# Kernel optimization log

Measured on AMD Instinct MI355X. Metric: run time of the kernel, lower is better.

## Reference

```python
import jax, jax.numpy as jnp
from jax import lax
import numpy as np

D_MODEL = 1024
BATCH = 4
SEQ = 4096
DEPTH = 2

GRID_W = 64
CTX_LEN = 256
HEAD_DIM = 64
ROPE_BASE = 10000.0
EPS = 1e-6
NEG = -1e30
A_Q_HEADS = D_MODEL // (2 * HEAD_DIM)
A_KV_HEADS = 2
WINDOW = 128
BLOCK = 128
B_DV = 128
B_DK = 64
B_HEADS = D_MODEL // (2 * B_DV)
GATE_RANK = 16
GATE_TAU = 16.0
GLA_CHUNK = 64
C_HEADS = D_MODEL // HEAD_DIM
NA_ROWS = 8
NA_COLS = 16
NA_QCOLS = 16
NA_KCOLS = 32
D_FF = -(-8 * D_MODEL // (3 * 256)) * 256

A_Q = A_Q_HEADS * HEAD_DIM
A_KV = A_KV_HEADS * HEAD_DIM
B_QK = B_HEADS * B_DK
B_V = B_HEADS * B_DV
AB_SIZES = (A_Q, A_KV, A_KV, B_QK, B_QK, B_V, B_V, GATE_RANK, GATE_RANK)
AB_SPLITS = [int(s) for s in np.cumsum(AB_SIZES)[:-1]]
AB_IN = int(sum(AB_SIZES))
AB_OUT = A_Q + B_V
N_EVEN = (DEPTH + 1) // 2
N_ODD = DEPTH // 2


def rms_norm(x, g):
    xf = x.astype(jnp.float32)
    y = xf * lax.rsqrt(jnp.mean(xf * xf, axis=-1, keepdims=True) + EPS)
    return (y * g.astype(jnp.float32)).astype(x.dtype)


def to_heads(t, n):
    b, s, _ = t.shape
    return t.reshape(b, s, n, -1).transpose(0, 2, 1, 3)


def from_heads(t):
    b, n, s, d = t.shape
    return t.transpose(0, 2, 1, 3).reshape(b, s, n * d)


def axial_angles(T):
    nf = HEAD_DIM // 4
    inv = ROPE_BASE ** (-jnp.arange(nf, dtype=jnp.float32) / nf)
    t = jnp.arange(T)
    row = (t // GRID_W).astype(jnp.float32)
    col = (t % GRID_W).astype(jnp.float32)
    return row[:, None] * inv[None, :], col[:, None] * inv[None, :]


def rope_2d(t, ang_r, ang_c):
    half = t.shape[-1] // 2
    def rot(u, ang):
        u1, u2 = jnp.split(u, 2, axis=-1)
        cos = jnp.cos(ang).astype(u.dtype)
        sin = jnp.sin(ang).astype(u.dtype)
        return jnp.concatenate([u1 * cos - u2 * sin, u2 * cos + u1 * sin], axis=-1)
    return jnp.concatenate([rot(t[..., :half], ang_r), rot(t[..., half:], ang_c)], axis=-1)


def window_attention(q, k, v, qc, kc, vc, sink, need_ctx):
    b, hq, T, dh = q.shape
    hkv = k.shape[1]
    g = hq // hkv
    nb = T // BLOCK
    scale = dh ** -0.5
    qb = q.reshape(b, hkv, g, nb, BLOCK, dh)

    def band(t):
        tp = jnp.pad(t, ((0, 0), (0, 0), (BLOCK, BLOCK), (0, 0))).reshape(b, hkv, nb + 2, BLOCK, dh)
        return jnp.concatenate([tp[:, :, :-2], tp[:, :, 1:-1], tp[:, :, 2:]], axis=3)

    kb, vb = band(k), band(v)
    s_loc = jnp.einsum('bhgnqd,bhnkd->bhgnqk', qb, kb).astype(jnp.float32) * scale
    qpos = jnp.arange(nb)[:, None] * BLOCK + jnp.arange(BLOCK)[None, :]
    kpos = (jnp.arange(nb)[:, None] - 1) * BLOCK + jnp.arange(3 * BLOCK)[None, :]
    valid = ((jnp.abs(qpos[:, :, None] - kpos[:, None, :]) <= WINDOW)
             & (kpos >= 0)[:, None, :] & (kpos < T)[:, None, :])
    s_loc = jnp.where(valid, s_loc, NEG)
    s_ctx = jnp.einsum('bhgnqd,bhld->bhgnql', qb, kc).astype(jnp.float32) * scale
    sink_f = sink.astype(jnp.float32).reshape(1, hkv, g, 1, 1, 1)
    sink_l = jnp.broadcast_to(sink_f, s_loc.shape[:-1] + (1,))
    p = jax.nn.softmax(jnp.concatenate([s_loc, s_ctx, sink_l], axis=-1), axis=-1)
    nk = 3 * BLOCK
    L = kc.shape[2]
    o = (jnp.einsum('bhgnqk,bhnkd->bhgnqd', p[..., :nk].astype(v.dtype), vb)
         + jnp.einsum('bhgnql,bhld->bhgnqd', p[..., nk:nk + L].astype(v.dtype), vc))
    o = o.reshape(b, hq, T, dh)
    oc = None
    if need_ctx:
        qcb = qc.reshape(b, hkv, g, L, dh)
        sc = jnp.einsum('bhgqd,bhkd->bhgqk', qcb, kc).astype(jnp.float32) * scale
        sink_c = jnp.broadcast_to(sink.astype(jnp.float32).reshape(1, hkv, g, 1, 1), sc.shape[:-1] + (1,))
        pc = jax.nn.softmax(jnp.concatenate([sc, sink_c], axis=-1), axis=-1)
        oc = jnp.einsum('bhgqk,bhkd->bhgqd', pc[..., :L].astype(vc.dtype), vc).reshape(b, hq, L, dh)
    return o, oc


def gla_chunked(q, k, v, log_a, s0):
    b, h, T, dk = q.shape
    dv = v.shape[-1]
    n = T // GLA_CHUNK
    r = lambda t: t.reshape(b, h, n, GLA_CHUNK, t.shape[-1])
    q, k, v, la = r(q), r(k), r(v), r(log_a)
    cum = jnp.cumsum(la, axis=3)
    cum_last = cum[:, :, :, -1:, :]
    qg = q * jnp.exp(cum)
    kg = k * jnp.exp(-cum)
    kd = k * jnp.exp(cum_last - cum)
    causal = jnp.tril(jnp.ones((GLA_CHUNK, GLA_CHUNK), dtype=bool))
    att = jnp.where(causal, jnp.einsum('bhncd,bhnsd->bhncs', qg, kg), 0.0)
    o = jnp.einsum('bhncs,bhnsv->bhncv', att, v)
    ds = jnp.einsum('bhncd,bhncv->bhndv', kd, v)
    decay = jnp.exp(cum_last[:, :, :, 0, :])

    def step(s, inp):
        dcy, d = inp
        return dcy[..., None] * s + d, s

    s_fin, s_in = lax.scan(step, s0, (jnp.moveaxis(decay, 2, 0), jnp.moveaxis(ds, 2, 0)))
    s_in = jnp.moveaxis(s_in, 0, 2)
    o = o + jnp.einsum('bhncd,bhndv->bhncv', qg, s_in)
    return o.reshape(b, h, T, dv), s_fin


def gla_final_state(k, v, log_a):
    cum = jnp.cumsum(log_a, axis=2)
    kd = k * jnp.exp(cum[:, :, -1:, :] - cum)
    return jnp.einsum('bhtd,bhtv->bhdv', kd, v)


def bidir_gla(q, k, v, lf, lb, qc, kc, vc, lfc, lbc, need_ctx):
    flip = lambda t: t[:, :, ::-1]
    b, h, _, dk = q.shape
    dv = v.shape[-1]
    oc = None
    if need_ctx:
        zero = jnp.zeros((b, h, dk, dv), jnp.float32)
        oc_f, sc_f = gla_chunked(qc, kc, vc, lfc, zero)
        oc_b, sc_b = gla_chunked(flip(qc), flip(kc), flip(vc), flip(lbc), zero)
        oc = oc_f + flip(oc_b)
    else:
        sc_f = gla_final_state(kc, vc, lfc)
        sc_b = gla_final_state(flip(kc), flip(vc), flip(lbc))
    o_f, _ = gla_chunked(q, k, v, lf, sc_f)
    o_b, _ = gla_chunked(flip(q), flip(k), flip(v), flip(lb), sc_b)
    return o_f + flip(o_b), oc


def parallel_window_gla(hl, hc, w_in, w_out, sink, gf_w, gf_b, gb_w, gb_b, norm_g, ang_r, ang_c, need_ctx):
    def project(h):
        aq, ak, av, bq, bk, bv, bo, rf, rb = jnp.split(h @ w_in, AB_SPLITS, axis=-1)
        log_f = jax.nn.log_sigmoid((rf @ gf_w + gf_b).astype(jnp.float32)) / GATE_TAU
        log_b = jax.nn.log_sigmoid((rb @ gb_w + gb_b).astype(jnp.float32)) / GATE_TAU
        a = (to_heads(aq, A_Q_HEADS), to_heads(ak, A_KV_HEADS), to_heads(av, A_KV_HEADS))
        g = (to_heads(bq, B_HEADS).astype(jnp.float32) * B_DK ** -0.5,
             to_heads(bk, B_HEADS).astype(jnp.float32),
             to_heads(bv, B_HEADS).astype(jnp.float32),
             to_heads(log_f, B_HEADS), to_heads(log_b, B_HEADS))
        return a, g, bo

    (aq, ak, av), (bq, bk, bv, lf, lb), bo = project(hl)
    (aqc, akc, avc), (bqc, bkc, bvc, lfc, lbc), boc = project(hc)
    aq = rope_2d(aq, ang_r, ang_c)
    ak = rope_2d(ak, ang_r, ang_c)
    oa, oac = window_attention(aq, ak, av, aqc, akc, avc, sink, need_ctx)
    ob, obc = bidir_gla(bq, bk, bv, lf, lb, bqc, bkc, bvc, lfc, lbc, need_ctx)

    def gla_out(o, og):
        o = o * lax.rsqrt(jnp.mean(o * o, axis=-1, keepdims=True) + EPS)
        o = o * norm_g.astype(jnp.float32).reshape(B_HEADS, 1, B_DV)
        return from_heads(o).astype(og.dtype) * jax.nn.silu(og)

    yl = jnp.concatenate([from_heads(oa), gla_out(ob, bo)], axis=-1) @ w_out
    yc = None
    if need_ctx:
        yc = jnp.concatenate([from_heads(oac), gla_out(obc, boc)], axis=-1) @ w_out
    return yl, yc


def neighbourhood_attention(q, k, v, kc, vc, rel_bias):
    b, h, T, dh = q.shape
    rows = T // GRID_W
    kh = min(NA_ROWS, rows)
    scale = dh ** -0.5
    n_seg = GRID_W // NA_QCOLS
    kg = k.reshape(b, h, rows, GRID_W, dh)
    vg = v.reshape(b, h, rows, GRID_W, dh)
    qcol = np.arange(GRID_W).reshape(n_seg, NA_QCOLS)
    cs = np.clip(qcol - NA_COLS // 2, 0, GRID_W - NA_COLS)
    seg_start = np.clip(np.arange(n_seg) * NA_QCOLS - NA_COLS // 2, 0, GRID_W - NA_KCOLS)
    keycol = seg_start[:, None] + np.arange(NA_KCOLS)[None, :]
    col_ok = (keycol[:, None, :] >= cs[:, :, None]) & (keycol[:, None, :] < cs[:, :, None] + NA_COLS)
    col_off = np.clip(keycol[:, None, :] - qcol[:, :, None] + NA_COLS - 1, 0, 2 * NA_COLS - 2)
    bias_cols = rel_bias.astype(jnp.float32)[:, :, col_off]
    col_ok = jnp.asarray(col_ok)[:, :, None, :]

    def row_block(args):
        r, q_row = args
        rs = jnp.clip(r - kh // 2, 0, rows - kh)
        k_seg = lax.dynamic_slice_in_dim(kg, rs, kh, axis=2)[:, :, :, keycol]
        v_seg = lax.dynamic_slice_in_dim(vg, rs, kh, axis=2)[:, :, :, keycol]
        q_seg = q_row.reshape(b, h, n_seg, NA_QCOLS, dh)
        s = jnp.einsum('bhjqd,bhrjkd->bhjqrk', q_seg, k_seg).astype(jnp.float32) * scale
        row_off = rs + jnp.arange(kh) - r + NA_ROWS - 1
        bias = bias_cols[:, row_off].transpose(0, 2, 3, 1, 4)
        s = jnp.where(col_ok, s + bias[None], NEG)
        s_loc = s.reshape(b, h, n_seg, NA_QCOLS, kh * NA_KCOLS)
        s_ctx = jnp.einsum('bhjqd,bhld->bhjql', q_seg, kc).astype(jnp.float32) * scale
        p = jax.nn.softmax(jnp.concatenate([s_loc, s_ctx], axis=-1), axis=-1)
        nloc = kh * NA_KCOLS
        p_loc = p[..., :nloc].reshape(b, h, n_seg, NA_QCOLS, kh, NA_KCOLS).astype(v.dtype)
        o = (jnp.einsum('bhjqrk,bhrjkd->bhjqd', p_loc, v_seg)
             + jnp.einsum('bhjql,bhld->bhjqd', p[..., nloc:].astype(vc.dtype), vc))
        return o.reshape(b, h, GRID_W, dh)

    q_rows = jnp.moveaxis(q.reshape(b, h, rows, GRID_W, dh), 2, 0)
    out = lax.map(row_block, (jnp.arange(rows), q_rows))
    return jnp.moveaxis(out, 0, 2).reshape(b, h, T, dh)


def neighbourhood_mixer(hl, hc, w_in, w_out, rel_bias, need_ctx):
    q, k, v = [to_heads(t, C_HEADS) for t in jnp.split(hl @ w_in, 3, axis=-1)]
    qc, kc, vc = [to_heads(t, C_HEADS) for t in jnp.split(hc @ w_in, 3, axis=-1)]
    yl = from_heads(neighbourhood_attention(q, k, v, kc, vc, rel_bias)) @ w_out
    yc = None
    if need_ctx:
        sc = jnp.einsum('bhqd,bhkd->bhqk', qc, kc).astype(jnp.float32) * HEAD_DIM ** -0.5
        pc = jax.nn.softmax(sc, axis=-1).astype(vc.dtype)
        yc = from_heads(jnp.einsum('bhqk,bhkd->bhqd', pc, vc)) @ w_out
    return yl, yc
# ... rest of the reference not shown
```

## Files before the change

kernel.hip:

```cpp
#include <hip/hip_runtime.h>
#include <hip/hip_cooperative_groups.h>
#include <cstdio>
#include <cstdint>
namespace cg = cooperative_groups;
namespace pg8 {
#define PG8_LAS __attribute__((address_space(3)))
typedef unsigned short bf16_t;
typedef short bf16x8 __attribute__((ext_vector_type(8)));
typedef float f32x4 __attribute__((ext_vector_type(4)));
typedef unsigned u32x4 __attribute__((ext_vector_type(4)));
constexpr int BM = 256, BK = 64, HALF = 128, HTB = HALF * BK * 2  , STAGE_BYTES = 8 * HTB, NXCD = 8, WGM = 8;

__host__ __device__ __forceinline__ int lds_byte(int r, int c) { const int st = (r >> 4) * 2 + (c >> 5), rr = r & 15, cc = c & 31, ob = rr * 64 + cc * 2; return st * 1024 + (ob ^ (((ob >> 9) & 1) << 5)); }
__host__ __device__ __forceinline__ void stage_rc(int b, int& R, int& C) { const int st = b / 1024, sb = b % 1024, swz = sb ^ (((sb >> 9) & 1) << 5); R = (st >> 1) * 16 + swz / 64; C = (st & 1) * 32 + (swz % 64) / 2; }
__host__ __device__ __forceinline__ int perm32(int rho) { const int n = rho >> 4, i = rho & 15; return 8 * (i >> 2) + 4 * n + (i & 3); }

struct Unit { int pm, pn; };
struct Gemm { const bf16_t* A; const bf16_t* Bt; int M, N, K, Kext; };

struct StaticOrder {
    int nM, nN, nwg, G, c;
    __host__ __device__ void init(int M, int N, int G_, int c_) { nM = M / BM; nN = N / BM; nwg = nM * nN; G = G_; c = c_; }
    __host__ __device__ bool next(int i, Unit& u) const {
        const long L = (long)i * G + c; if (L >= nwg) return false;
// ... 419 lines not shown
    return fmaxf(__uint_as_float(r2[0]), __uint_as_float(r2[1]));
}
DI float xsum_quads(float x) {
    unsigned u = __float_as_uint(x);
    auto r = __builtin_amdgcn_permlane16_swap(u, u, false, false);
    u = __float_as_uint(__uint_as_float(r[0]) + __uint_as_float(r[1]));
    auto r2 = __builtin_amdgcn_permlane32_swap(u, u, false, false);
    return __uint_as_float(r2[0]) + __uint_as_float(r2[1]);
}
struct KVFrag { bf16x8 kf[2][2]; bf16x8 vf[4]; };
DI void kv_load(KVFrag& f, const bf16* kp, int kld, const bf16* vp, int vld, int fr, int fq) {
#pragma unroll
    for (int h = 0; h < 2; ++h)
#pragma unroll
        for (int ks = 0; ks < 2; ++ks) f.kf[h][ks] = *(const bf16x8*)(kp + (size_t)((fr >> 2) * 8 + h * 4 + (fr & 3)) * kld + ks * 32 + fq * 8);
#pragma unroll
    for (int nt = 0; nt < 4; ++nt) f.vf[nt] = *(const bf16x8*)(vp + (size_t)(nt * 16 + fr) * vld + fq * 8);
}
template <int MODE>
DI void attn_one(f32x4 (&o)[4], float& mrun, float& lrun, const bf16x8 (&qf)[2], const KVFrag& f, float sc2, int d0, unsigned okmask, const float (&bias)[8]) {
    f32x4 s0 = {0.f, 0.f, 0.f, 0.f}, s1 = {0.f, 0.f, 0.f, 0.f};
    s0 = MFMA16(f.kf[0][0], qf[0], s0); s0 = MFMA16(f.kf[0][1], qf[1], s0);
    s1 = MFMA16(f.kf[1][0], qf[0], s1); s1 = MFMA16(f.kf[1][1], qf[1], s1);
    float sv[8] = {s0[0], s0[1], s0[2], s0[3], s1[0], s1[1], s1[2], s1[3]};
    float mx = -1e30f;
#pragma unroll
    for (int i = 0; i < 8; ++i) {
        float t = sv[i] * sc2;
        if (MODE == 1) { const int dd = d0 - i; t = (dd >= -128 && dd <= 128) ? t : -1e30f; }
        if (MODE == 2) { t = ((okmask >> i) & 1u) ? t + bias[i] : -1e30f; }
        sv[i] = t; mx = fmaxf(mx, t);
    }
    mx = xmax_quads(mx);
    {
        const float mn = fmaxf(mrun, mx), alpha = fast_exp2(mrun - mn);
        lrun *= alpha; mrun = mn;
#pragma unroll
        for (int nt = 0; nt < 4; ++nt) o[nt] = o[nt] * alpha;
    }
    float p[8], ps = 0.f;
#pragma unroll
    for (int i = 0; i < 8; ++i) { p[i] = fast_exp2(sv[i] - mrun); ps += p[i]; }
    lrun += xsum_quads(ps);
    const bf16x8 pf = pack8(p);
#pragma unroll
    for (int nt = 0; nt < 4; ++nt) o[nt] = MFMA16(f.vf[nt], pf, o[nt]);
}
DI void attn_store1(const f32x4 (&o)[4], float lrun, bf16* op, int fq) {
    const float inv = 1.0f / lrun;
#pragma unroll
    for (int nt = 0; nt < 4; ++nt) { u32x2 w; w.x = pk2(o[nt][0] * inv, o[nt][1] * inv); w.y = pk2(o[nt][2] * inv, o[nt][3] * inv);
        *(u32x2*)(op + nt * 16 + fq * 4) = w; }
}

DI void window_attn_tile(const Args& a, int wt, int lane) {
    const bf16* P = (const bf16*)(a.ws + WS_P); const bf16* VtA = (const bf16*)(a.ws + WS_YF); bf16* O = (bf16*)(a.ws + WS_HO);
    const int fr = lane & 15, fq = lane >> 4;
    const bool isctx = wt >= 2048;
    int b, kvh, q0; size_t qrow;
    if (!isctx) { b = wt >> 9; kvh = (wt >> 8) & 1; q0 = (wt & 255) * 16; qrow = (size_t)b * SEQ + q0 + fr; }
    else { const int ct = wt - 2048; b = ct >> 5; kvh = (ct >> 4) & 1; q0 = (ct & 15) * 16; qrow = (size_t)NLAT + b * CTXL + q0 + fr; }
    bf16x8 qf[4][2]; f32x4 o[4][4]; float mrun[4], lrun[4];
#pragma unroll
    for (int g = 0; g < 4; ++g) {
#pragma unroll
        for (int ks = 0; ks < 2; ++ks) qf[g][ks] = *(const bf16x8*)(P + qrow * LDP0 + C_AQ + (kvh * 4 + g) * 64 + ks * 32 + fq * 8);
#pragma unroll
        for (int nt = 0; nt < 4; ++nt) o[g][nt] = (f32x4){0.f, 0.f, 0.f, 0.f};
        mrun[g] = a.in[I_SINK][kvh * 4 + g] * LOG2E; lrun[g] = 1.0f;
    }
    const float sc2 = 0.125f * LOG2E;
    const float nob[8] = {0.f, 0.f, 0.f, 0.f, 0.f, 0.f, 0.f, 0.f};
    const bf16* vbase = VtA + (size_t)((b * 2 + kvh) * 64) * KEYS;
    const bf16* kctx = P + (size_t)(NLAT + b * CTXL) * LDP0 + C_AK + kvh * 64;
    const bf16* kloc = P + (size_t)(b * SEQ) * LDP0 + C_AK + kvh * 64;
    const int tlo = (q0 - 128 > 0 ? q0 - 128 : 0) & ~31, thi = (q0 + 16 + 128 < SEQ) ? q0 + 16 + 128 : SEQ;
    const int ntile = isctx ? 8 : 8 + (thi - tlo + 31) / 32;
#define WIN_LOAD(F, t) do { const int t_ = (t); const int k0_ = t_ < 8 ? t_ * 32 : tlo + (t_ - 8) * 32; \
        kv_load(F, (t_ < 8 ? kctx : kloc) + (size_t)k0_ * LDP0, LDP0, vbase + (t_ < 8 ? SEQ : 0) + k0_, KEYS, fr, fq); } while (0)
#define WIN_PROC(F, t) do { const int t_ = (t); const int d0_ = t_ < 8 ? 0 : q0 + fr - (tlo + (t_ - 8) * 32) - fq * 8; \
        _Pragma("unroll") for (int g = 0; g < 4; ++g) attn_one<1>(o[g], mrun[g], lrun[g], qf[g], F, sc2, d0_, 0u, nob); } while (0)
    KVFrag A, B;
    WIN_LOAD(A, 0);
    for (int t = 0; t < ntile; t += 2) {
        WIN_LOAD(B, (t + 1 < ntile ? t + 1 : ntile - 1));
        WIN_PROC(A, t);
        WIN_LOAD(A, (t + 2 < ntile ? t + 2 : ntile - 1));
        if (t + 1 < ntile) WIN_PROC(B, t + 1);
    }
#undef WIN_LOAD
#undef WIN_PROC
#pragma unroll
    for (int g = 0; g < 4; ++g) attn_store1(o[g], lrun[g], O + qrow * D + (kvh * 4 + g) * 64, fq);
}

template <int NR>
DI void na_attn_group(const Args& a, int gid, int lane, LAS float* btab  ) {
    const bf16* P = (const bf16*)(a.ws + WS_P); const bf16* VtC = (const bf16*)(a.ws + WS_YF); bf16* O = (bf16*)(a.ws + WS_HO);
    const int fr = lane & 15, fq = lane >> 4;
    constexpr int NRG = 64 / NR; const int j = gid & 3, r0 = ((gid >> 2) % NRG) * NR, h = ((gid >> 2) / NRG) & 15, b = (gid >> 2) / (NRG * 16);
    { const float* relb = a.in[I_RELB] + h * 465;
      for (int i = lane; i < 465; i += 64) btab[i] = relb[i] * LOG2E;
      asm volatile("s_waitcnt vmcnt(0) lgkmcnt(0)" ::: "memory"); }
    bf16x8 qf[NR][2]; f32x4 o[NR][4]; float mrun[NR], lrun[NR];
#pragma unroll
    for (int qi = 0; qi < NR; ++qi) { const size_t qrow = (size_t)b * SEQ + (r0 + qi) * 64 + j * 16 + fr;
#pragma unroll
        for (int ks = 0; ks < 2; ++ks) qf[qi][ks] = *(const bf16x8*)(P + qrow * LDP1 + h * 64 + ks * 32 + fq * 8);
#pragma unroll
        for (int nt = 0; nt < 4; ++nt) o[qi][nt] = (f32x4){0.f, 0.f, 0.f, 0.f};
        mrun[qi] = -1e30f; lrun[qi] = 0.f; }
    const float sc2 = 0.125f * LOG2E;
    const float nob[8] = {0.f, 0.f, 0.f, 0.f, 0.f, 0.f, 0.f, 0.f};
    const bf16* vbase = VtC + (size_t)((b * 16 + h) * 64) * KEYS;
    const bf16* kctx = P + (size_t)(NLAT + b * CTXL) * LDP1 + 1024 + h * 64;
    const bf16* kloc = P + (size_t)(b * SEQ) * LDP1 + 1024 + h * 64;
    const int seg_start = j == 0 ? 0 : (j == 1 ? 8 : (j == 2 ? 24 : 32));
    const int qcol = j * 16 + fr; const int cs = qcol - 8 < 0 ? 0 : (qcol - 8 > 48 ? 48 : qcol - 8);
    unsigned okmask = 0u; int coloff[8];
#pragma unroll
    for (int i = 0; i < 8; ++i) { const int keycol = seg_start + fq * 8 + i; if (keycol >= cs && keycol < cs + 16) okmask |= 1u << i;
        int co = keycol - qcol + 15; co = co < 0 ? 0 : (co > 30 ? 30 : co); coloff[i] = co; }
    const int rsa = r0 - 4 < 0 ? 0 : (r0 - 4 > 56 ? 56 : r0 - 4);
    const int rsb = r0 + NR - 1 - 4 < 0 ? 0 : (r0 + NR - 1 - 4 > 56 ? 56 : r0 + NR - 1 - 4);
    const int nloc = rsb + 8 - rsa, ntile = 8 + nloc;
#define NA_LOAD(F, t) do { const int t_ = (t); const int k0_ = t_ < 8 ? t_ * 32 : (rsa + t_ - 8) * 64 + seg_start; \
        kv_load(F, (t_ < 8 ? kctx : kloc) + (size_t)k0_ * LDP1, LDP1, vbase + (t_ < 8 ? SEQ : 0) + k0_, KEYS, fr, fq); } while (0)
#define NA_PROC(F, t) do { const int t_ = (t); \
        if (t_ < 8) { _Pragma("unroll") for (int qi = 0; qi < NR; ++qi) attn_one<0>(o[qi], mrun[qi], lrun[qi], qf[qi], F, sc2, 0, 0u, nob); } \
        else { const int R_ = rsa + t_ - 8; \
            _Pragma("unroll") for (int qi = 0; qi < NR; ++qi) { const int r_ = r0 + qi; const int rs_ = r_ - 4 < 0 ? 0 : (r_ - 4 > 56 ? 56 : r_ - 4); \
                if (R_ >= rs_ && R_ < rs_ + 8) { const LAS float* rb_ = btab + (R_ - r_ + 7) * 31; float bias_[8]; \
                    _Pragma("unroll") for (int e = 0; e < 8; ++e) bias_[e] = rb_[coloff[e]]; \
                    attn_one<2>(o[qi], mrun[qi], lrun[qi], qf[qi], F, sc2, 0, okmask, bias_); } } } } while (0)
    if (NR <= 2) {
        KVFrag A, B;
        NA_LOAD(A, 0);
        for (int t = 0; t < ntile; t += 2) {
            NA_LOAD(B, (t + 1 < ntile ? t + 1 : ntile - 1));
            NA_PROC(A, t);
            NA_LOAD(A, (t + 2 < ntile ? t + 2 : ntile - 1));
            if (t + 1 < ntile) NA_PROC(B, t + 1);
        }
    } else {
        KVFrag A;
        for (int t = 0; t < ntile; ++t) { NA_LOAD(A, t); NA_PROC(A, t); }
    }
#undef NA_LOAD
#undef NA_PROC
#pragma unroll
    for (int qi = 0; qi < NR; ++qi) attn_store1(o[qi], lrun[qi], O + ((size_t)b * SEQ + (r0 + qi) * 64 + j * 16 + fr) * D + h * 64, fq);
}

constexpr int NA_KC = 0, NA_VC = 36864, NA_KR = 70656, NA_VR = 89088, NA_BT = 107520;
DI void kv_load_lds(KVFrag& f, const LAS unsigned short* kimg, const LAS unsigned short* vimg, int vpitch, int fr, int fq) {
#pragma unroll
    for (int h = 0; h < 2; ++h)
#pragma unroll
        for (int ks = 0; ks < 2; ++ks) f.kf[h][ks] = *(const LAS bf16x8*)(kimg + ((fr >> 2) * 8 + h * 4 + (fr & 3)) * 72 + ks * 32 + fq * 8);
#pragma unroll
    for (int nt = 0; nt < 4; ++nt) f.vf[nt] = *(const LAS bf16x8*)(vimg + (nt * 16 + fr) * vpitch + fq * 8);
}
DI void na_attn_unit(const Args& a, LAS unsigned char* lds, int unit, int tid, int lane, int wave) {
    const bf16* P = (const bf16*)(a.ws + WS_P); const bf16* VtC = (const bf16*)(a.ws + WS_YF); bf16* O = (bf16*)(a.ws + WS_HO);
    LAS unsigned short* KC = (LAS unsigned short*)(lds + NA_KC); LAS unsigned short* VC = (LAS unsigned short*)(lds + NA_VC);
    LAS unsigned short* KR = (LAS unsigned short*)(lds + NA_KR); LAS unsigned short* VR = (LAS unsigned short*)(lds + NA_VR); LAS float* bt = (LAS float*)(lds + NA_BT);
    const int fr = lane & 15, fq = lane >> 4;
    const int r0 = (unit & 15) * 4, h = (unit >> 4) & 15, b = unit >> 8;
    const int qr = r0 + (wave >> 1), jb = (wave & 1) * 2;
    const bf16* vglob = VtC + (size_t)((b * 16 + h) * 64) * KEYS;
    const bf16* kglob = P + (size_t)(b * SEQ) * LDP1 + 1024 + h * 64;
    const int rsa = r0 - 4 < 0 ? 0 : (r0 - 4 > 56 ? 56 : r0 - 4);
    const int rsb = r0 + 3 - 4 < 0 ? 0 : (r0 + 3 - 4 > 56 ? 56 : r0 + 3 - 4);
    const int nloc = rsb + 8 - rsa;
    for (int i = tid; i < 465; i += NTHR) bt[i] = a.in[I_RELB][h * 465 + i] * LOG2E;
    { const int row = tid >> 1, half = tid & 1; const bf16* src = P + (size_t)(NLAT + b * CTXL + row) * LDP1 + 1024 + h * 64 + half * 32;
#pragma unroll
      for (int i = 0; i < 4; ++i) *(LAS u32x4*)(KC + row * 72 + half * 32 + i * 8) = *(const u32x4*)(src + i * 8); }
    { const int d = tid >> 3, ch = tid & 7; const bf16* src = vglob + (size_t)d * KEYS + SEQ + ch * 32;
#pragma unroll
      for (int i = 0; i < 4; ++i) *(LAS u32x4*)(VC + d * 264 + ch * 32 + i * 8) = *(const u32x4*)(src + i * 8); }
    const int srow = tid >> 3, sch = (tid & 7) * 8;
    { const u32x4 kreg = *(const u32x4*)(kglob + (size_t)(rsa * 64 + srow) * LDP1 + sch), vreg = *(const u32x4*)(vglob + (size_t)srow * KEYS + rsa * 64 + sch);
      *(LAS u32x4*)(KR + srow * 72 + sch) = kreg; *(LAS u32x4*)(VR + srow * 72 + sch) = vreg; }
    bf16x8 qf[2][2]; f32x4 o[2][4]; float mrun[2], lrun[2];
#pragma unroll
    for (int qi = 0; qi < 2; ++qi) { const size_t qrow = (size_t)b * SEQ + qr * 64 + (jb + qi) * 16 + fr;
#pragma unroll
        for (int ks = 0; ks < 2; ++ks) qf[qi][ks] = *(const bf16x8*)(P + qrow * LDP1 + h * 64 + ks * 32 + fq * 8);
#pragma unroll
        for (int nt = 0; nt < 4; ++nt) o[qi][nt] = (f32x4){0.f, 0.f, 0.f, 0.f};
        mrun[qi] = -1e30f; lrun[qi] = 0.f; }
    const float sc2 = 0.125f * LOG2E;
    const float nob[8] = {0.f, 0.f, 0.f, 0.f, 0.f, 0.f, 0.f, 0.f};
    __syncthreads();
    for (int t8 = 0; t8 < 8; ++t8) { KVFrag F; kv_load_lds(F, KC + t8 * 32 * 72, VC + t8 * 32, 264, fr, fq);
#pragma unroll
        for (int qi = 0; qi < 2; ++qi) attn_one<0>(o[qi], mrun[qi], lrun[qi], qf[qi], F, sc2, 0, 0u, nob); }
    int seg_start[2], cbase[2]; unsigned okmask[2];
#pragma unroll
    for (int qi = 0; qi < 2; ++qi) { const int j = jb + qi; seg_start[qi] = j == 0 ? 0 : (j == 1 ? 8 : (j == 2 ? 24 : 32));
        const int qcol = j * 16 + fr; const int cs = qcol - 8 < 0 ? 0 : (qcol - 8 > 48 ? 48 : qcol - 8);
        unsigned m = 0u;
#pragma unroll
        for (int i = 0; i < 8; ++i) { const int keycol = seg_start[qi] + fq * 8 + i; if (keycol >= cs && keycol < cs + 16) m |= 1u << i; }
        okmask[qi] = m; cbase[qi] = seg_start[qi] + fq * 8 - qcol + 15; }
    const int rsq = qr - 4 < 0 ? 0 : (qr - 4 > 56 ? 56 : qr - 4);
    for (int t = 0; t < nloc; ++t) {
        const int R = rsa + t, cur = t & 1;
        u32x4 kreg = {0u, 0u, 0u, 0u}, vreg = {0u, 0u, 0u, 0u};
        if (t + 1 < nloc) { kreg = *(const u32x4*)(kglob + (size_t)((R + 1) * 64 + srow) * LDP1 + sch); vreg = *(const u32x4*)(vglob + (size_t)srow * KEYS + (R + 1) * 64 + sch); }
        if (R >= rsq && R < rsq + 8) {
            const LAS float* rb = bt + (R - qr + 7) * 31;
#pragma unroll
            for (int qi = 0; qi < 2; ++qi) { KVFrag F; kv_load_lds(F, KR + cur * 4608 + seg_start[qi] * 72, VR + cur * 4608 + seg_start[qi], 72, fr, fq);
                float bias[8];
#pragma unroll
                for (int e = 0; e < 8; ++e) { int co = cbase[qi] + e; co = co < 0 ? 0 : (co > 30 ? 30 : co); bias[e] = rb[co]; }
                attn_one<2>(o[qi], mrun[qi], lrun[qi], qf[qi], F, sc2, 0, okmask[qi], bias); }
        }
        if (t + 1 < nloc) { *(LAS u32x4*)(KR + (cur ^ 1) * 4608 + srow * 72 + sch) = kreg; *(LAS u32x4*)(VR + (cur ^ 1) * 4608 + srow * 72 + sch) = vreg; }
        __syncthreads();
    }
#pragma unroll
    for (int qi = 0; qi < 2; ++qi) attn_store1(o[qi], lrun[qi], O + ((size_t)b * SEQ + qr * 64 + (jb + qi) * 16 + fr) * D + h * 64, fq);
}

DI void vt_unit(const bf16* P, int ldp, int vcol, int nh, bf16* Vt, int unit, LAS unsigned char* scr, int lane) {
    const int kb = unit % 68, bh = unit / 68, h = bh % nh, b = bh / nh;
    const size_t row0 = kb < 64 ? (size_t)b * SEQ + kb * 64 : (size_t)NLAT + b * CTXL + (kb - 64) * 64;
    LAS unsigned short* t = (LAS unsigned short*)scr;
#pragma unroll
    for (int i = 0; i < 8; ++i) { const int key = (lane >> 3) + 8 * i, ch = lane & 7;
        const u32x4 v = *(const u32x4*)(P + (row0 + key) * ldp + vcol + h * 64 + ch * 8);
        *(LAS u32x4*)(t + key * 72 + ch * 8) = v; }
    asm volatile("s_waitcnt lgkmcnt(0)" ::: "memory");
    bf16* dst = Vt + (size_t)(bh * 64 + lane) * KEYS + kb * 64;
#pragma unroll
    for (int g8 = 0; g8 < 8; ++g8) { unsigned short e[8];
#pragma unroll
        for (int i = 0; i < 8; ++i) e[i] = t[(g8 * 8 + i) * 72 + lane];
        u32x4 w; w.x = e[0] | ((unsigned)e[1] << 16); w.y = e[2] | ((unsigned)e[3] << 16); w.z = e[4] | ((unsigned)e[5] << 16); w.w = e[6] | ((unsigned)e[7] << 16);
        *(u32x4*)(dst + g8 * 8) = w; }
    asm volatile("s_waitcnt lgkmcnt(0)" ::: "memory");
}

constexpr int L_GW = 0, L_CUM = 4608, L_A = 21248, L_B = 30464, L_ATT = 39680, L_VT = 48896, L_SSQ = 67328, L_TOT = 67840;
DI size_t chunk_row0(int b, int n) { return n < 64 ? (size_t)b * SEQ + n * 64 : (size_t)NLAT + b * CTXL + (n - 64) * 64; }
DI float* cum_ptr(const Args& a, int dir, int bh, int n) { return (float*)(a.ws + (dir ? WS_CUM1 : WS_CUM0)) + (size_t)(bh * NCHUNK + n) * 4096; }
DI float* st_ptr(const Args& a, int seq, int n) { return n < 64 ? a.out + (size_t)(seq * 64 + n) * 8192 : (float*)(a.ws + WS_STC) + (size_t)(seq * 4 + (n - 64)) * 8192; }

DI void gla_cum(const Args& a, LAS unsigned char* lds, const bf16* P, size_t row0, int h, int dir, int tid) {
    LAS float* rfl = (LAS float*)(lds + L_GW); LAS float* tot = (LAS float*)(lds + L_TOT); LAS float* cum = (LAS float*)(lds + L_CUM);
    const float* gw = a.in[dir ? I_GBW : I_GFW]; const float* gb = a.in[dir ? I_GBB : I_GFB];
    const int lane = tid & 63, w = tid >> 6;
    { const int c = tid >> 3, r2 = (tid & 7) * 2; const unsigned v = *(const unsigned*)(P + (row0 + c) * LDP0 + (dir ? C_RB : C_RF) + r2);
      rfl[c * 16 + r2] = __uint_as_float(v << 16); rfl[c * 16 + r2 + 1] = __uint_as_float(v & 0xffff0000u); }
    float gwr[16];
#pragma unroll
    for (int r = 0; r < 16; ++r) gwr[r] = gw[r * 256 + h * 64 + lane];
    const float gbv = gb[h * 64 + lane];
    __syncthreads();
    float la[8];
#pragma unroll
    for (int i = 0; i < 8; ++i) { const int c = w * 8 + i; float x = gbv;
#pragma unroll
        for (int r = 0; r < 16; ++r) x += rfl[c * 16 + r] * gwr[r];
        la[i] = (fminf(x, 0.f) - __logf(1.0f + __expf(-fabsf(x)))) * (1.0f / 16.0f); }
    if (dir == 0) {
#pragma unroll
        for (int i = 1; i < 8; ++i) la[i] += la[i - 1];
        tot[w * 64 + lane] = la[7];
    } else {
#pragma unroll
        for (int i = 6; i >= 0; --i) la[i] += la[i + 1];
        tot[w * 64 + lane] = la[0];
    }
    __syncthreads();
    float off = 0.f;
#pragma unroll
    for (int w2 = 0; w2 < 8; ++w2) { const float t = tot[w2 * 64 + lane]; off += ((dir == 0) ? (w2 < w) : (w2 > w)) ? t : 0.f; }
#pragma unroll
    for (int i = 0; i < 8; ++i) cum[(w * 8 + i) * 65 + lane] = la[i] + off;
    __syncthreads();
}
DI void gla_load_vt(LAS unsigned char* lds, const bf16* P, size_t row0, int h, int tid) {
    LAS unsigned short* vT = (LAS unsigned short*)(lds + L_VT);
    const int c = tid >> 3, dg = tid & 7;
    const bf16* vp = P + (row0 + c) * LDP0 + C_BV + h * 128 + dg * 16;
    const bf16x8 v0 = *(const bf16x8*)vp, v1 = *(const bf16x8*)(vp + 8);
#pragma unroll
    for (int e = 0; e < 8; ++e) { vT[(dg * 16 + e) * 72 + c] = (unsigned short)v0[e]; vT[(dg * 16 + 8 + e) * 72 + c] = (unsigned short)v1[e]; }
}
DI void gla_g1_unit(const Args& a, LAS unsigned char* lds, int unit, int tid, int lane, int wave) {
    const bf16* P = (const bf16*)(a.ws + WS_P);
    const int n = unit % NCHUNK, seq = unit / NCHUNK, dir = seq & 1, h = (seq >> 1) & 3, b = seq >> 3;
    const size_t row0 = chunk_row0(b, n);
    const bf16x8 kraw = *(const bf16x8*)(P + (row0 + (tid >> 3)) * LDP0 + C_BK + h * 64 + (tid & 7) * 8);
    gla_load_vt(lds, P, row0, h, tid);
    gla_cum(a, lds, P, row0, h, dir, tid);
    LAS float* cum = (LAS float*)(lds + L_CUM); LAS unsigned short* kdT = (LAS unsigned short*)(lds + L_A); LAS unsigned short* vT = (LAS unsigned short*)(lds + L_VT);
    const int cend = dir ? 0 : 63;
    { const int c = tid >> 3, dg = tid & 7; float kk[8]; unpack8(kraw, kk);
#pragma unroll
      for (int dd = 0; dd < 8; ++dd) { const int d = dg * 8 + dd; const float v = kk[dd] * __expf(cum[cend * 65 + d] - cum[c * 65 + d]); kdT[d * 72 + c] = (unsigned short)(pk2(v, 0.f) & 0xffffu); } }
    { const int c = tid >> 3, dg = tid & 7; float* cp = cum_ptr(a, dir, seq >> 1, n) + c * 64 + dg * 8;
      *(f32x4*)cp = (f32x4){cum[c * 65 + dg * 8], cum[c * 65 + dg * 8 + 1], cum[c * 65 + dg * 8 + 2], cum[c * 65 + dg * 8 + 3]};
      *(f32x4*)(cp + 4) = (f32x4){cum[c * 65 + dg * 8 + 4], cum[c * 65 + dg * 8 + 5], cum[c * 65 + dg * 8 + 6], cum[c * 65 + dg * 8 + 7]}; }
    if (tid < 64) ((float*)(a.ws + WS_DEC))[(size_t)(seq * NCHUNK + n) * 64 + tid] = __expf(cum[cend * 65 + tid]);
    __syncthreads();
    const int fr = lane & 15, fq = lane >> 4;
    bf16x8 av[2];
#pragma unroll
    for (int ks = 0; ks < 2; ++ks) av[ks] = *(const LAS bf16x8*)(vT + (wave * 16 + fr) * 72 + ks * 32 + fq * 8);
    float* st = st_ptr(a, seq, n);
#pragma unroll
    for (int nt = 0; nt < 4; ++nt) { f32x4 acc = {0.f, 0.f, 0.f, 0.f};
#pragma unroll
        for (int ks = 0; ks < 2; ++ks) { const bf16x8 bk = *(const LAS bf16x8*)(kdT + (nt * 16 + fr) * 72 + ks * 32 + fq * 8); acc = MFMA16(av[ks], bk, acc); }
#pragma unroll
        for (int r = 0; r < 4; ++r) st[(wave * 16 + fq * 4 + r) * 64 + nt * 16 + fr] = acc[r]; }
    __syncthreads();
}
DI void gla_scan(const Args& a, int tid) {
    const float* DEC = (const float*)(a.ws + WS_DEC);
    for (int e = blockIdx.x * NTHR + tid; e < 32 * 8192; e += gridDim.x * NTHR) {
        const int seq = e >> 13, el = e & 8191, dk = el & 63, dir = seq & 1;
        float S = 0.f;
        for (int s4 = 0; s4 < NCHUNK; s4 += 4) {
            float* p[4]; float t[4], dc[4];
#pragma unroll
            for (int i = 0; i < 4; ++i) { const int step = s4 + i; const int n = dir == 0 ? (step < 4 ? 64 + step : step - 4) : (step < 4 ? 67 - step : 67 - step);
                p[i] = st_ptr(a, seq, n) + el; t[i] = *p[i]; dc[i] = DEC[(size_t)(seq * NCHUNK + n) * 64 + dk]; }
#pragma unroll
            for (int i = 0; i < 4; ++i) { *p[i] = S; S = dc[i] * S + t[i]; }
        }
    }
}
DI void gla_g3_unit(const Args& a, LAS unsigned char* lds, int unit, int tid, int lane, int wave) {
    const bf16* P = (const bf16*)(a.ws + WS_P); bf16* O = (bf16*)(a.ws + WS_HO);
    const int n = unit % NCHUNK, bh = unit / NCHUNK, h = bh & 3, b = bh >> 2;
    const size_t row0 = chunk_row0(b, n);
    LAS float* cum = (LAS float*)(lds + L_CUM); LAS unsigned short* qg = (LAS unsigned short*)(lds + L_A); LAS unsigned short* kg = (LAS unsigned short*)(lds + L_B);
    LAS unsigned short* att = (LAS unsigned short*)(lds + L_ATT); LAS unsigned short* vT = (LAS unsigned short*)(lds + L_VT); LAS float* ssq = (LAS float*)(lds + L_SSQ);
    const int fr = lane & 15, fq = lane >> 4, ct = wave & 3, dvh = wave >> 2;
    gla_load_vt(lds, P, row0, h, tid);
    f32x4 acc[4];
#pragma unroll
    for (int nt = 0; nt < 4; ++nt) acc[nt] = (f32x4){0.f, 0.f, 0.f, 0.f};
    const bf16x8 qraw = *(const bf16x8*)(P + (row0 + (tid >> 3)) * LDP0 + C_BQ + h * 64 + (tid & 7) * 8), kraw = *(const bf16x8*)(P + (row0 + (tid >> 3)) * LDP0 + C_BK + h * 64 + (tid & 7) * 8);
    for (int dir = 0; dir < 2; ++dir) {
        const float* cp = cum_ptr(a, dir, bh, n) + (tid >> 3) * 64 + (tid & 7) * 8;
        const f32x4 c0 = *(const f32x4*)cp, c1 = *(const f32x4*)(cp + 4);
        const float* st = st_ptr(a, (bh * 2 + dir), n);
        f32x4 sraw[4][2][2];
#pragma unroll
        for (int nt = 0; nt < 4; ++nt)
#pragma unroll
            for (int ks = 0; ks < 2; ++ks) { const float* sp = st + ((dvh * 4 + nt) * 16 + fr) * 64 + ks * 32 + fq * 8; sraw[nt][ks][0] = *(const f32x4*)sp; sraw[nt][ks][1] = *(const f32x4*)(sp + 4); }
        { const int c = tid >> 3, dg = tid & 7; float qq[8], kk[8], oq[8], ok[8];
          const float cu8[8] = {c0[0], c0[1], c0[2], c0[3], c1[0], c1[1], c1[2], c1[3]};
          unpack8(qraw, qq); unpack8(kraw, kk);
#pragma unroll
          for (int dd = 0; dd < 8; ++dd) { const float cu = cu8[dd]; oq[dd] = qq[dd] * 0.125f * __expf(cu); ok[dd] = kk[dd] * __expf(-cu); }
          *(LAS bf16x8*)(qg + c * 72 + dg * 8) = pack8(oq); *(LAS bf16x8*)(kg + c * 72 + dg * 8) = pack8(ok); }
        __syncthreads();
        bf16x8 bq[2];
#pragma unroll
        for (int ks = 0; ks < 2; ++ks) bq[ks] = *(const LAS bf16x8*)(qg + (ct * 16 + fr) * 72 + ks * 32 + fq * 8);
#pragma unroll
        for (int si = 0; si < 2; ++si) { const int st = dvh * 2 + si; f32x4 s = {0.f, 0.f, 0.f, 0.f};
#pragma unroll
            for (int ks = 0; ks < 2; ++ks) { const bf16x8 ak = *(const LAS bf16x8*)(kg + (st * 16 + fr) * 72 + ks * 32 + fq * 8); s = MFMA16(ak, bq[ks], s); }
            const int cpos = ct * 16 + fr; float pv[4];
#pragma unroll
            for (int r = 0; r < 4; ++r) { const int spos = st * 16 + fq * 4 + r; const bool keep = dir == 0 ? (spos <= cpos) : (spos >= cpos); pv[r] = keep ? s[r] : 0.f; }
            u32x2 w; w.x = pk2(pv[0], pv[1]); w.y = pk2(pv[2], pv[3]);
            *(LAS u32x2*)(att + cpos * 72 + st * 16 + fq * 4) = w; }
        __syncthreads();
        bf16x8 ba[2];
#pragma unroll
        for (int ks = 0; ks < 2; ++ks) ba[ks] = *(const LAS bf16x8*)(att + (ct * 16 + fr) * 72 + ks * 32 + fq * 8);
#pragma unroll
        for (int nt = 0; nt < 4; ++nt) { const int dvt = dvh * 4 + nt;
#pragma unroll
            for (int ks = 0; ks < 2; ++ks) {
                const bf16x8 av = *(const LAS bf16x8*)(vT + (dvt * 16 + fr) * 72 + ks * 32 + fq * 8);
                acc[nt] = MFMA16(av, ba[ks], acc[nt]);
                const f32x4 s0 = sraw[nt][ks][0], s1 = sraw[nt][ks][1];
                const float sf[8] = {s0[0], s0[1], s0[2], s0[3], s1[0], s1[1], s1[2], s1[3]};
                acc[nt] = MFMA16(pack8(sf), bq[ks], acc[nt]); } }
        __syncthreads();
    }
    float sq = 0.f;
#pragma unroll
    for (int nt = 0; nt < 4; ++nt) sq += (acc[nt][0] * acc[nt][0] + acc[nt][1] * acc[nt][1]) + (acc[nt][2] * acc[nt][2] + acc[nt][3] * acc[nt][3]);
    sq += __shfl_xor(sq, 16); sq += __shfl_xor(sq, 32);
    if (fq == 0) ssq[wave * 16 + fr] = sq;
    __syncthreads();
    const float tot = ssq[wave * 16 + fr] + ssq[(wave ^ 4) * 16 + fr];
    const float rstd = __builtin_amdgcn_rsqf(tot * (1.0f / 128.0f) + EPS);
    const size_t row = row0 + ct * 16 + fr;
#pragma unroll
    for (int nt = 0; nt < 4; ++nt) { const int dv0 = (dvh * 4 + nt) * 16 + fq * 4;
        const f32x4 g4 = *(const f32x4*)(a.in[I_GNORM] + h * 128 + dv0);
        const u32x2 bw = *(const u32x2*)(P + row * LDP0 + C_BO + h * 128 + dv0);
        const float g0 = __uint_as_float(bw.x << 16), g1 = __uint_as_float(bw.x & 0xffff0000u), g2 = __uint_as_float(bw.y << 16), g3 = __uint_as_float(bw.y & 0xffff0000u);
        u32x2 w; w.x = pk2(acc[nt][0] * rstd * g4[0] * silu_f(g0), acc[nt][1] * rstd * g4[1] * silu_f(g1));
        w.y = pk2(acc[nt][2] * rstd * g4[2] * silu_f(g2), acc[nt][3] * rstd * g4[3] * silu_f(g3));
        *(u32x2*)(O + row * D + 512 + h * 128 + dv0) = w; }
    __syncthreads();
}

DI void rope_row(bf16* prow, int t, int lane) {
    const int prow_pos = t >> 6, pcol_pos = t & 63;
#pragma unroll
    for (int i = 0; i < 5; ++i) { const int pi = lane + 64 * i, head = pi >> 5, rem = pi & 31, half = rem >> 4, j = rem & 15;
        const int c1 = head * 64 + half * 32 + j, pos = half ? pcol_pos : prow_pos;
        const float cs = ROPE_COS[pos * 16 + j], sn = ROPE_SIN[pos * 16 + j];
        const float u1 = bf2f(prow[c1]), u2 = bf2f(prow[c1 + 16]);
        prow[c1] = (unsigned short)(pk2(u1 * cs - u2 * sn, 0.f) & 0xffffu); prow[c1 + 16] = (unsigned short)(pk2(u2 * cs + u1 * sn, 0.f) & 0xffffu); }
}

constexpr int NPHASE = 19;
#ifndef NA_NR
#define NA_NR 2
#endif
#ifndef PROBE_MASK
#define PROBE_MASK 0u
#endif
#define REPS(k) (((PROBE_MASK >> (k)) & 1u) ? 2 : 1)
__global__ void __launch_bounds__(NTHR, 2) fwd_kernel(Args a) {
    extern __shared__ __attribute__((aligned(16))) unsigned char lds_raw[];
    LAS unsigned char* lds = (LAS unsigned char*)lds_raw;
    const int tid = threadIdx.x, lane = tid & 63, wave = __builtin_amdgcn_readfirstlane(tid >> 6);
    const int G = gridDim.x, gw = blockIdx.x * NWAVES + wave, NGW = G * NWAVES;
    unsigned char* ws = a.ws;
    const int lo = a.ph_lo, hi = a.ph_hi;
#define IN(k) (lo <= (k) && (k) < hi)
#ifndef PROBE_SYNC
#define PROBE_SYNC 1
#endif
    volatile LAS unsigned* MISC = (volatile LAS unsigned*)(lds + 131072 + 320);
    if (tid < 32) MISC[tid] = 0u;
    __syncthreads();
    unsigned* barw = (unsigned*)(ws + WS_CTL);
    XcdBarrier xbar; xbar.bar = barw; xbar.x = 0; xbar.st = MISC + 8;
    if (hi - lo > 1) {
        if (blockIdx.x == 0) { for (int i = tid; i < XCD_BAR_WORDS; i += NTHR) barw[i] = 0u; }
        cg::this_grid().sync();
        xbar = xcd_barrier_post(barw, MISC + 8);
    }
#define SEAM(k) do { if (IN(k) && IN((k) + 1)) { for (int sr_ = 0; sr_ < PROBE_SYNC; ++sr_) xcd_barrier(xbar); } } while (0)
    bf16* H = (bf16*)(ws + WS_HO); bf16* YF = (bf16*)(ws + WS_YF); bf16* P = (bf16*)(ws + WS_P);

    if (IN(0)) { for (int rep = 0; rep < REPS(0); ++rep) { phase_prologue(a, lds, tid, lane, wave); __syncthreads(); } } SEAM(0);
    if (IN(1)) { for (int rep = 0; rep < REPS(1); ++rep) phase_rows(a, 0, 0, lane, wave); } SEAM(1);
    if (IN(2)) { pg8::Gemm g{H, (const bf16*)(ws + WS_WABI), MT, LDP0, D, D}; pg8::StaticOrder S; S.init(MT, LDP0, G, (int)blockIdx.x);
        EpiStore E{P, LDP0}; pg8::gemm_phase<EpiStore, pg8::StaticOrder, true, true>(lds, g, S, E); if (REPS(2) > 1) { pg8::gemm_phase<EpiStore, pg8::StaticOrder, true, true>(lds, g, S, E); } } SEAM(2);
    if (IN(3)) {
        for (int rep = 0; rep < REPS(3); ++rep) for (int u = blockIdx.x; u < 32 * NCHUNK; u += G) gla_g1_unit(a, lds, u, tid, lane, wave);
        __syncthreads();
        for (int m = gw; m < NLAT; m += NGW) rope_row(P + (size_t)m * LDP0, m & 4095, lane);
        for (int u = gw; u < NBATCH * 2 * 68; u += NGW) vt_unit(P, LDP0, C_AV, 2, YF, u, lds + wave * 16384, lane);
    } SEAM(3);
    if (IN(4)) {
        for (int rep = 0; rep < REPS(4); ++rep) for (int wt = gw; wt < 2176; wt += NGW) window_attn_tile(a, wt, lane);
        gla_scan(a, tid);
    } SEAM(4);
    if (IN(5)) { for (int rep = 0; rep < REPS(5); ++rep) for (int u = blockIdx.x; u < 16 * NCHUNK; u += G) gla_g3_unit(a, lds, u, tid, lane, wave); } SEAM(5);
    if (IN(6)) { pg8::Gemm g{H, (const bf16*)(ws + WS_WABO), NLAT, D, D, D}; pg8::StaticOrder S; S.init(NLAT, D, G, (int)blockIdx.x);
        EpiStore E{YF, D}; pg8::gemm_phase<EpiStore, pg8::StaticOrder, true, true>(lds, g, S, E); if (REPS(6) > 1) { pg8::gemm_phase<EpiStore, pg8::StaticOrder, true, true>(lds, g, S, E); }
        { const int bx = (int)blockIdx.x, kc = bx >> 4, uu = bx & 15; OneUnit S1{uu >> 2, uu & 3, bx < 64};
          pg8::Gemm g1{H + (size_t)NLAT * D + kc * 256, (const bf16*)(ws + WS_WABO) + kc * 256, NCTX, D, D, 256};
          EpiStore E1{(bf16*)(ws + WS_PART) + (size_t)kc * NCTX * D, D}; pg8::gemm_phase<EpiStore, OneUnit, true, true>(lds, g1, S1, E1); } } SEAM(6);
    if (IN(7)) { for (int rep = 0; rep < REPS(7); ++rep) phase_rows(a, 1, 0, lane, wave); } SEAM(7);
    if (IN(8)) { pg8::Gemm g{H, (const bf16*)(ws + WS_WFI), MT, 2 * FF, D, D}; pg8::StaticOrder S; S.init(MT, 2 * FF, G, (int)blockIdx.x);
        EpiSwiglu E{P, FF}; pg8::gemm_phase<EpiSwiglu, pg8::StaticOrder, true, true>(lds, g, S, E); if (REPS(8) > 1) { pg8::gemm_phase<EpiSwiglu, pg8::StaticOrder, true, true>(lds, g, S, E); } } SEAM(8);
    if (IN(9)) { pg8::Gemm g{P, (const bf16*)(ws + WS_WFO), NLAT, D, FF, FF}; pg8::StaticOrder S; S.init(NLAT, D, G, (int)blockIdx.x);
        EpiStore E{YF, D}; pg8::gemm_phase<EpiStore, pg8::StaticOrder, true, true>(lds, g, S, E); if (REPS(9) > 1) { pg8::gemm_phase<EpiStore, pg8::StaticOrder, true, true>(lds, g, S, E); }
        { const int bx = (int)blockIdx.x, kc = bx >> 4, uu = bx & 15; OneUnit S1{uu >> 2, uu & 3, bx < 176};
          pg8::Gemm g1{P + (size_t)NLAT * FF + kc * 256, (const bf16*)(ws + WS_WFO) + kc * 256, NCTX, D, FF, 256};
          EpiStore E1{(bf16*)(ws + WS_PART) + (size_t)kc * NCTX * D, D}; pg8::gemm_phase<EpiStore, OneUnit, true, true>(lds, g1, S1, E1); } } SEAM(9);
    if (IN(10)) { phase_rows(a, 2, 0, lane, wave); } SEAM(10);
    if (IN(11)) { pg8::Gemm g{H, (const bf16*)(ws + WS_WNI), MT, LDP1, D, D}; pg8::StaticOrder S; S.init(MT, LDP1, G, (int)blockIdx.x);
        EpiStore E{P, LDP1}; pg8::gemm_phase<EpiStore, pg8::StaticOrder, true, true>(lds, g, S, E); if (REPS(11) > 1) { pg8::gemm_phase<EpiStore, pg8::StaticOrder, true, true>(lds, g, S, E); } } SEAM(11);
    if (IN(12)) { for (int rep = 0; rep < REPS(12); ++rep) for (int u = gw; u < NBATCH * 16 * 68; u += NGW) vt_unit(P, LDP1, 2048, 16, YF, u, lds + wave * 16384, lane); } SEAM(12);
    if (IN(13)) { for (int rep = 0; rep < REPS(13); ++rep) for (int u = blockIdx.x; u < 1024; u += G) na_attn_unit(a, lds, u, tid, lane, wave); } SEAM(13);
    if (IN(14)) { pg8::Gemm g{H, (const bf16*)(ws + WS_WNO), NLAT, D, D, D}; pg8::StaticOrder S; S.init(NLAT, D, G, (int)blockIdx.x);
        EpiStore E{YF, D}; pg8::gemm_phase<EpiStore, pg8::StaticOrder, true, true>(lds, g, S, E); if (REPS(14) > 1) { pg8::gemm_phase<EpiStore, pg8::StaticOrder, true, true>(lds, g, S, E); } } SEAM(14);
    if (IN(15)) { phase_rows(a, 1, 1, lane, wave); } SEAM(15);
    if (IN(16)) { pg8::Gemm g{H, (const bf16*)(ws + WS_WFI) + (size_t)5632 * 1024, NLAT, 2 * FF, D, D}; pg8::StaticOrder S; S.init(NLAT, 2 * FF, G, (int)blockIdx.x);
        EpiSwiglu E{P, FF}; pg8::gemm_phase<EpiSwiglu, pg8::StaticOrder, true, true>(lds, g, S, E); if (REPS(16) > 1) { pg8::gemm_phase<EpiSwiglu, pg8::StaticOrder, true, true>(lds, g, S, E); } } SEAM(16);
    if (IN(17)) { pg8::Gemm g{P, (const bf16*)(ws + WS_WFO) + (size_t)1024 * FF, NLAT, D, FF, FF}; pg8::StaticOrder S; S.init(NLAT, D, G, (int)blockIdx.x);
        EpiStore E{YF, D}; pg8::gemm_phase<EpiStore, pg8::StaticOrder, true, true>(lds, g, S, E); if (REPS(17) > 1) { pg8::gemm_phase<EpiStore, pg8::StaticOrder, true, true>(lds, g, S, E); } } SEAM(17);
    if (IN(18)) { phase_rows(a, 2, 1, lane, wave); }
#undef IN
#undef SEAM
}

extern "C" void kernel_launch(void* const* d_in, const int* in_sizes, int n_in, void* d_out, int out_size, void* d_ws, size_t ws_size, hipStream_t stream) {
    static int grid = 0;
    if (grid == 0) {
        if (n_in != 23 || out_size != NLAT * D || ws_size < WS_END) { fprintf(stderr, "kernel_launch: unexpected problem shape (n_in %d, out %d, ws %zu)\n", n_in, out_size, ws_size); grid = -1; return; }
        int dev = 0, cus = 0, per_cu = 0;
        (void)hipGetDevice(&dev); (void)hipDeviceGetAttribute(&cus, hipDeviceAttributeMultiprocessorCount, dev);
        if (hipFuncSetAttribute((const void*)fwd_kernel, hipFuncAttributeMaxDynamicSharedMemorySize, LDS_BYTES) != hipSuccess) { fprintf(stderr, "kernel_launch: hipFuncSetAttribute failed\n"); grid = -1; return; }
        (void)hipOccupancyMaxActiveBlocksPerMultiprocessor(&per_cu, (const void*)fwd_kernel, NTHR, LDS_BYTES);
        if (per_cu < 1) per_cu = 1;
        (void)hipGetLastError();
        grid = cus * per_cu;
    }
    if (grid < 0) return;
    Args a{};
    for (int i = 0; i < 23; ++i) a.in[i] = (const float*)d_in[i];
    a.out = (float*)d_out; a.ws = (unsigned char*)d_ws;
#if COOP
    a.ph_lo = 0; a.ph_hi = NPHASE;
    void* args[] = {&a};
    hipError_t e = hipLaunchCooperativeKernel((const void*)fwd_kernel, dim3(grid), dim3(NTHR), args, LDS_BYTES, stream);
    if (e != hipSuccess) fprintf(stderr, "cooperative launch failed: %s (grid %d)\n", hipGetErrorString(e), grid);
#else
    for (int p = 0; p < NPHASE; ++p) { a.ph_lo = p; a.ph_hi = p + 1; hipLaunchKernelGGL(fwd_kernel, dim3(grid), dim3(NTHR), LDS_BYTES, stream, a); }
#endif
}
```

Measured before the change: 1.385 ms.

## Read V row-major with LDS transpose loads and drop separate V-transpose phase

The neighbourhood-attention unit now stages V in its natural row-major layout straight from the projection buffer. It builds the MFMA B-operand fragments with ds_read_tr16_b64 transposing LDS reads instead of reading a pre-transposed V image. This removes the whole V-transpose phase (phase 12) and its grid-wide barrier, along with a global write and re-read of V. LDS offsets are shifted to fit the new context-V pitch, and correctness depends on the transpose-read lane mapping matching the fragment layout.

```diff
diff --git a/kernel.hip b/kernel.hip
--- a/kernel.hip
+++ b/kernel.hip
@@ -595,36 +595,48 @@
     for (int qi = 0; qi < NR; ++qi) attn_store1(o[qi], lrun[qi], O + ((size_t)b * SEQ + (r0 + qi) * 64 + j * 16 + fr) * D + h * 64, fq);
 }
 
-constexpr int NA_KC = 0, NA_VC = 36864, NA_KR = 70656, NA_VR = 89088, NA_BT = 107520;
-DI void kv_load_lds(KVFrag& f, const LAS unsigned short* kimg, const LAS unsigned short* vimg, int vpitch, int fr, int fq) {
+constexpr int NA_KC = 0, NA_VC = 36864, NA_KR = 73728, NA_VR = 92160, NA_BT = 110592;
+typedef short s16x4 __attribute__((ext_vector_type(4)));
+DI void kv_load_lds(KVFrag& f, const LAS unsigned short* kimg, const LAS unsigned short* vimg  , int fr, int fq) {
 #pragma unroll
     for (int h = 0; h < 2; ++h)
 #pragma unroll
         for (int ks = 0; ks < 2; ++ks) f.kf[h][ks] = *(const LAS bf16x8*)(kimg + ((fr >> 2) * 8 + h * 4 + (fr & 3)) * 72 + ks * 32 + fq * 8);
-#pragma unroll
-    for (int nt = 0; nt < 4; ++nt) f.vf[nt] = *(const LAS bf16x8*)(vimg + (nt * 16 + fr) * vpitch + fq * 8);
+#ifdef NA_PLAIN_V
+#pragma unroll
+    for (int nt = 0; nt < 4; ++nt) { bf16x8 v;
+#pragma unroll
+        for (int j = 0; j < 8; ++j) v[j] = (short)vimg[(fq * 8 + j) * 72 + nt * 16 + fr];
+        f.vf[nt] = v; }
+    return;
+#endif
+    typedef LAS s16x4* trp_t;
+    const LAS unsigned short* vb = vimg + (fq * 8 + (fr >> 2)) * 72 + (fr & 3) * 4;
+    const s16x4 l0 = __builtin_amdgcn_ds_read_tr16_b64_v4i16((trp_t)(vb)),      h0 = __builtin_amdgcn_ds_read_tr16_b64_v4i16((trp_t)(vb + 288));
+    const s16x4 l1 = __builtin_amdgcn_ds_read_tr16_b64_v4i16((trp_t)(vb + 16)), h1 = __builtin_amdgcn_ds_read_tr16_b64_v4i16((trp_t)(vb + 304));
+    const s16x4 l2 = __builtin_amdgcn_ds_read_tr16_b64_v4i16((trp_t)(vb + 32)), h2 = __builtin_amdgcn_ds_read_tr16_b64_v4i16((trp_t)(vb + 320));
+    const s16x4 l3 = __builtin_amdgcn_ds_read_tr16_b64_v4i16((trp_t)(vb + 48)), h3 = __builtin_amdgcn_ds_read_tr16_b64_v4i16((trp_t)(vb + 336));
+    f.vf[0] = __builtin_shufflevector(l0, h0, 0, 1, 2, 3, 4, 5, 6, 7); f.vf[1] = __builtin_shufflevector(l1, h1, 0, 1, 2, 3, 4, 5, 6, 7);
+    f.vf[2] = __builtin_shufflevector(l2, h2, 0, 1, 2, 3, 4, 5, 6, 7); f.vf[3] = __builtin_shufflevector(l3, h3, 0, 1, 2, 3, 4, 5, 6, 7);
 }
 DI void na_attn_unit(const Args& a, LAS unsigned char* lds, int unit, int tid, int lane, int wave) {
-    const bf16* P = (const bf16*)(a.ws + WS_P); const bf16* VtC = (const bf16*)(a.ws + WS_YF); bf16* O = (bf16*)(a.ws + WS_HO);
+    const bf16* P = (const bf16*)(a.ws + WS_P); bf16* O = (bf16*)(a.ws + WS_HO);
     LAS unsigned short* KC = (LAS unsigned short*)(lds + NA_KC); LAS unsigned short* VC = (LAS unsigned short*)(lds + NA_VC);
     LAS unsigned short* KR = (LAS unsigned short*)(lds + NA_KR); LAS unsigned short* VR = (LAS unsigned short*)(lds + NA_VR); LAS float* bt = (LAS float*)(lds + NA_BT);
     const int fr = lane & 15, fq = lane >> 4;
     const int r0 = (unit & 15) * 4, h = (unit >> 4) & 15, b = unit >> 8;
     const int qr = r0 + (wave >> 1), jb = (wave & 1) * 2;
-    const bf16* vglob = VtC + (size_t)((b * 16 + h) * 64) * KEYS;
     const bf16* kglob = P + (size_t)(b * SEQ) * LDP1 + 1024 + h * 64;
+    const bf16* vglob = P + (size_t)(b * SEQ) * LDP1 + 2048 + h * 64;
     const int rsa = r0 - 4 < 0 ? 0 : (r0 - 4 > 56 ? 56 : r0 - 4);
     const int rsb = r0 + 3 - 4 < 0 ? 0 : (r0 + 3 - 4 > 56 ? 56 : r0 + 3 - 4);
     const int nloc = rsb + 8 - rsa;
     for (int i = tid; i < 465; i += NTHR) bt[i] = a.in[I_RELB][h * 465 + i] * LOG2E;
     { const int row = tid >> 1, half = tid & 1; const bf16* src = P + (size_t)(NLAT + b * CTXL + row) * LDP1 + 1024 + h * 64 + half * 32;
 #pragma unroll
-      for (int i = 0; i < 4; ++i) *(LAS u32x4*)(KC + row * 72 + half * 32 + i * 8) = *(const u32x4*)(src + i * 8); }
-    { const int d = tid >> 3, ch = tid & 7; const bf16* src = vglob + (size_t)d * KEYS + SEQ + ch * 32;
-#pragma unroll
-      for (int i = 0; i < 4; ++i) *(LAS u32x4*)(VC + d * 264 + ch * 32 + i * 8) = *(const u32x4*)(src + i * 8); }
+      for (int i = 0; i < 4; ++i) { *(LAS u32x4*)(KC + row * 72 + half * 32 + i * 8) = *(const u32x4*)(src + i * 8); *(LAS u32x4*)(VC + row * 72 + half * 32 + i * 8) = *(const u32x4*)(src + 1024 + i * 8); } }
     const int srow = tid >> 3, sch = (tid & 7) * 8;
-    { const u32x4 kreg = *(const u32x4*)(kglob + (size_t)(rsa * 64 + srow) * LDP1 + sch), vreg = *(const u32x4*)(vglob + (size_t)srow * KEYS + rsa * 64 + sch);
+    { const u32x4 kreg = *(const u32x4*)(kglob + (size_t)(rsa * 64 + srow) * LDP1 + sch), vreg = *(const u32x4*)(vglob + (size_t)(rsa * 64 + srow) * LDP1 + sch);
       *(LAS u32x4*)(KR + srow * 72 + sch) = kreg; *(LAS u32x4*)(VR + srow * 72 + sch) = vreg; }
     bf16x8 qf[2][2]; f32x4 o[2][4]; float mrun[2], lrun[2];
 #pragma unroll
@@ -637,7 +649,7 @@
     const float sc2 = 0.125f * LOG2E;
     const float nob[8] = {0.f, 0.f, 0.f, 0.f, 0.f, 0.f, 0.f, 0.f};
     __syncthreads();
-    for (int t8 = 0; t8 < 8; ++t8) { KVFrag F; kv_load_lds(F, KC + t8 * 32 * 72, VC + t8 * 32, 264, fr, fq);
+    for (int t8 = 0; t8 < 8; ++t8) { KVFrag F; kv_load_lds(F, KC + t8 * 32 * 72, VC + t8 * 32 * 72, fr, fq);
 #pragma unroll
         for (int qi = 0; qi < 2; ++qi) attn_one<0>(o[qi], mrun[qi], lrun[qi], qf[qi], F, sc2, 0, 0u, nob); }
     int seg_start[2], cbase[2]; unsigned okmask[2];
@@ -652,11 +664,11 @@
     for (int t = 0; t < nloc; ++t) {
         const int R = rsa + t, cur = t & 1;
         u32x4 kreg = {0u, 0u, 0u, 0u}, vreg = {0u, 0u, 0u, 0u};
-        if (t + 1 < nloc) { kreg = *(const u32x4*)(kglob + (size_t)((R + 1) * 64 + srow) * LDP1 + sch); vreg = *(const u32x4*)(vglob + (size_t)srow * KEYS + (R + 1) * 64 + sch); }
+        if (t + 1 < nloc) { kreg = *(const u32x4*)(kglob + (size_t)((R + 1) * 64 + srow) * LDP1 + sch); vreg = *(const u32x4*)(vglob + (size_t)((R + 1) * 64 + srow) * LDP1 + sch); }
         if (R >= rsq && R < rsq + 8) {
             const LAS float* rb = bt + (R - qr + 7) * 31;
 #pragma unroll
-            for (int qi = 0; qi < 2; ++qi) { KVFrag F; kv_load_lds(F, KR + cur * 4608 + seg_start[qi] * 72, VR + cur * 4608 + seg_start[qi], 72, fr, fq);
+            for (int qi = 0; qi < 2; ++qi) { KVFrag F; kv_load_lds(F, KR + cur * 4608 + seg_start[qi] * 72, VR + cur * 4608 + seg_start[qi] * 72, fr, fq);
                 float bias[8];
 #pragma unroll
                 for (int e = 0; e < 8; ++e) { int co = cbase[qi] + e; co = co < 0 ? 0 : (co > 30 ? 30 : co); bias[e] = rb[co]; }
@@ -928,7 +940,6 @@
     if (IN(10)) { phase_rows(a, 2, 0, lane, wave); } SEAM(10);
     if (IN(11)) { pg8::Gemm g{H, (const bf16*)(ws + WS_WNI), MT, LDP1, D, D}; pg8::StaticOrder S; S.init(MT, LDP1, G, (int)blockIdx.x);
         EpiStore E{P, LDP1}; pg8::gemm_phase<EpiStore, pg8::StaticOrder, true, true>(lds, g, S, E); if (REPS(11) > 1) { pg8::gemm_phase<EpiStore, pg8::StaticOrder, true, true>(lds, g, S, E); } } SEAM(11);
-    if (IN(12)) { for (int rep = 0; rep < REPS(12); ++rep) for (int u = gw; u < NBATCH * 16 * 68; u += NGW) vt_unit(P, LDP1, 2048, 16, YF, u, lds + wave * 16384, lane); } SEAM(12);
     if (IN(13)) { for (int rep = 0; rep < REPS(13); ++rep) for (int u = blockIdx.x; u < 1024; u += G) na_attn_unit(a, lds, u, tid, lane, wave); } SEAM(13);
     if (IN(14)) { pg8::Gemm g{H, (const bf16*)(ws + WS_WNO), NLAT, D, D, D}; pg8::StaticOrder S; S.init(NLAT, D, G, (int)blockIdx.x);
         EpiStore E{YF, D}; pg8::gemm_phase<EpiStore, pg8::StaticOrder, true, true>(lds, g, S, E); if (REPS(14) > 1) { pg8::gemm_phase<EpiStore, pg8::StaticOrder, true, true>(lds, g, S, E); } } SEAM(14);
```

Measured after the change: 1.360 ms. About the same (-1.8%).
